# Optimization experiments

Hardware: AMD Instinct MI355X
Metric: run time of the kernel (lower is better)

Reference implementation:

```python
"""Hybrid decoder trunk: 2 layers with Hymba-style parallel head groups.

Each layer (sandwich RMSNorm around both sub-layers):
  h = RMSNorm(x)
  proj = h @ W_in   (one combined projection; columns = [mixer A u|v, mixer B q|k|v])
  mixer A: chunked causal gMLP spatial gating, 4 channel groups of 128, own 128x128
           lower-triangular position-mixing matrix per group: u * (W_s LN(v) + b)
  mixer B: 8 heads (head_dim 64), partial rotary (first 16 dims, theta 5e5), each head
           evaluated under 3 causal dilated sliding-window patterns (128,1),(512,4),(2048,16)
           with strided key gathers; the 3 outputs are mixed with weights proportional to
           their softmax denominators (LongNet mixture of dilations)
  y = W_out [RMSNorm(A) ; RMSNorm(B)];  x = x + RMSNorm(y)
  channel mixer: up-proj -> causal depthwise conv (width 3) -> GeGLU -> down-proj;
  x = x + RMSNorm(ffn)
Input  x: (BATCH, SEQ, D_MODEL) float32; output: (BATCH, SEQ, D_MODEL).
"""
import jax, jax.numpy as jnp
from jax import lax

D_MODEL = 1024
BATCH = 8
SEQ = 4096
DEPTH = 2

MIX_WIDTH = D_MODEL
A_WIDTH = MIX_WIDTH // 2
A_GROUPS = 4
A_GROUP_DIM = A_WIDTH // A_GROUPS
CHUNK = 128
B_WIDTH = MIX_WIDTH - A_WIDTH
HEAD_DIM = 64
B_HEADS = B_WIDTH // HEAD_DIM
ROT_DIM = HEAD_DIM // 4
ROPE_THETA = 500000.0
DILATED_PATTERNS = ((128, 1), (512, 4), (2048, 16))
IN_COLS = 2 * A_WIDTH + 3 * B_WIDTH
D_FF = 4 * D_MODEL
CONV_WIDTH = 3
EPS = 1e-6
NEG_INF = -1e30


def rmsnorm(x, g):
    xf = x.astype(jnp.float32)
    y = xf * lax.rsqrt(jnp.mean(xf * xf, axis=-1, keepdims=True) + EPS)
    return (y * g.astype(jnp.float32)).astype(x.dtype)


def layernorm(x, g, b):
    xf = x.astype(jnp.float32)
    mu = jnp.mean(xf, axis=-1, keepdims=True)
    xc = xf - mu
    y = xc * lax.rsqrt(jnp.mean(xc * xc, axis=-1, keepdims=True) + EPS)
    return (y * g.astype(jnp.float32) + b.astype(jnp.float32)).astype(x.dtype)


def partial_rope(x):
    s = x.shape[1]
    half = ROT_DIM // 2
    inv = ROPE_THETA ** (-jnp.arange(0, ROT_DIM, 2, dtype=jnp.float32) / ROT_DIM)
    ang = jnp.arange(s, dtype=jnp.float32)[:, None] * inv[None, :]
    cos = jnp.cos(ang)[None, :, None, :]
    sin = jnp.sin(ang)[None, :, None, :]
    xf = x.astype(jnp.float32)
    x1, x2 = xf[..., :half], xf[..., half:ROT_DIM]
    out = jnp.concatenate([x1 * cos - x2 * sin, x2 * cos + x1 * sin, xf[..., ROT_DIM:]], axis=-1)
    return out.astype(x.dtype)


def dilated_branch(q, k, v, window, dilation):
    """Causal dilated sliding window: query t attends t, t-d, ..., t-window.
    Keys are gathered by stride (residue classes mod d), then a banded block
    pattern (current + previous block of `band` positions) is applied.
    Returns output (B, S, H, Dh) float32 and log-sum-exp (B, S, H) float32."""
    bsz, s, h, dh = q.shape
    band = window // dilation
    n = s // dilation
    nb = -(-n // band)
    pad = nb * band - n

    def to_blocks(t):
        t = t.reshape(bsz, n, dilation, h, dh).transpose(0, 2, 1, 3, 4)
        t = jnp.pad(t, ((0, 0), (0, 0), (0, pad), (0, 0), (0, 0)))
        return t.reshape(bsz, dilation, nb, band, h, dh)

    def with_prev(t):
        prev = jnp.pad(t[:, :, :-1], ((0, 0), (0, 0), (1, 0), (0, 0), (0, 0), (0, 0)))
        return jnp.concatenate([prev, t], axis=3)

    qb = to_blocks(q)
    kc = with_prev(to_blocks(k))
    vc = with_prev(to_blocks(v))
    scores = jnp.einsum('brnqhd,brnkhd->brnhqk', qb, kc).astype(jnp.float32) * (dh ** -0.5)
    qi = jnp.arange(band)[:, None]
    kj = jnp.arange(2 * band)[None, :]
    dist = qi + band - kj
    blk = jnp.arange(nb)[:, None, None]
    valid = (dist >= 0) & (dist <= band) & (blk * band + kj - band >= 0)
    scores = jnp.where(valid[None, None, :, None], scores, NEG_INF)
    m = jnp.max(scores, axis=-1, keepdims=True)
    p = jnp.exp(scores - m)
    l = jnp.sum(p, axis=-1, keepdims=True)
    o = jnp.einsum('brnhqk,brnkhd->brnqhd', p.astype(v.dtype), vc).astype(jnp.float32)
    l_t = l[..., 0].transpose(0, 1, 2, 4, 3)
    lse = (m[..., 0] + jnp.log(l[..., 0])).transpose(0, 1, 2, 4, 3)
    o = o / l_t[..., None]
    o = o.reshape(bsz, dilation, nb * band, h, dh)[:, :, :n]
    o = o.transpose(0, 2, 1, 3, 4).reshape(bsz, s, h, dh)
    lse = lse.reshape(bsz, dilation, nb * band, h)[:, :, :n]
    lse = lse.transpose(0, 2, 1, 3).reshape(bsz, s, h)
    return o, lse


def mixer_spatial_gating(za, v_norm_g, v_norm_b, w_spatial, b_spatial):
    bsz, s, _ = za.shape
    za = jax.nn.gelu(za, approximate=False)
    u, va = za[..., :A_WIDTH], za[..., A_WIDTH:]
    va = layernorm(va, v_norm_g, v_norm_b)
    vch = va.reshape(bsz, s // CHUNK, CHUNK, A_GROUPS, A_GROUP_DIM)
    ws = w_spatial * jnp.tril(jnp.ones((CHUNK, CHUNK), dtype=w_spatial.dtype))
    sg = jnp.einsum('gpq,bnqgc->bnpgc', ws, vch) + b_spatial.T[None, None, :, :, None]
    return u * sg.reshape(bsz, s, A_WIDTH)


def mixer_dilated_attention(zb):
    bsz, s, _ = zb.shape
    qkv = zb.reshape(bsz, s, 3, B_HEADS, HEAD_DIM)
    q = partial_rope(qkv[:, :, 0])
    k = partial_rope(qkv[:, :, 1])
    v = qkv[:, :, 2]
    outs, lses = zip(*[dilated_branch(q, k, v, w, d) for (w, d) in DILATED_PATTERNS])
    alpha = jax.nn.softmax(jnp.stack(lses, axis=0), axis=0)
    o = jnp.sum(alpha[..., None] * jnp.stack(outs, axis=0), axis=0)
    return o.reshape(bsz, s, B_WIDTH).astype(zb.dtype)


def conv_ffn(h, w_up, conv_w, conv_b, w_down):
    s = h.shape[1]
    up = jnp.einsum('bsd,df->bsf', h, w_up)
    up_pad = jnp.pad(up, ((0, 0), (CONV_WIDTH - 1, 0), (0, 0)))
    conv = conv_b + sum(conv_w[i] * up_pad[:, i:i + s] for i in range(CONV_WIDTH))
    gate, val = conv[..., :D_FF], conv[..., D_FF:]
    y = jax.nn.gelu(gate, approximate=True) * val
    return jnp.einsum('bsf,fd->bsd', y, w_down)


def setup_inputs(seed: int = 0) -> dict:
    key = jax.random.key(seed)
    ks = jax.random.split(key, 18)
    f32 = jnp.float32

    def nrm(k, shape, scale):
        return jax.random.normal(k, shape, f32) * scale

    def gain(k, shape):
        return 1.0 + 0.05 * jax.random.normal(k, shape, f32)

    L = DEPTH
    return {
        'x': jax.random.normal(ks[0], (BATCH, SEQ, D_MODEL), f32),
        'pre_mix_norm': gain(ks[1], (L, D_MODEL)),
        'w_in': nrm(ks[2], (L, D_MODEL, IN_COLS), D_MODEL ** -0.5),
        'v_norm_g': gain(ks[3], (L, A_WIDTH)),
        'v_norm_b': nrm(ks[4], (L, A_WIDTH), 0.02),
        'w_spatial': nrm(ks[5], (L, A_GROUPS, CHUNK, CHUNK), CHUNK ** -0.5),
        'b_spatial': gain(ks[6], (L, A_GROUPS, CHUNK)),
        'out_norm_a': gain(ks[7], (L, A_WIDTH)),
        'out_norm_b': gain(ks[8], (L, B_WIDTH)),
        'w_out': nrm(ks[9], (L, MIX_WIDTH, D_MODEL), MIX_WIDTH ** -0.5),
        'post_mix_norm': gain(ks[10], (L, D_MODEL)),
        'pre_ffn_norm': gain(ks[11], (L, D_MODEL)),
        'w_up': nrm(ks[12], (L, D_MODEL, 2 * D_FF), D_MODEL ** -0.5),
        'conv_w': nrm(ks[13], (L, CONV_WIDTH, 2 * D_FF), CONV_WIDTH ** -0.5),
        'conv_b': nrm(ks[14], (L, 2 * D_FF), 0.02),
        'w_down': nrm(ks[15], (L, D_FF, D_MODEL), D_FF ** -0.5),
        'post_ffn_norm': gain(ks[16], (L, D_MODEL)),
    }


def reference(x, pre_mix_norm, w_in, v_norm_g, v_norm_b, w_spatial, b_spatial,
              out_norm_a, out_norm_b, w_out, post_mix_norm, pre_ffn_norm,
              w_up, conv_w, conv_b, w_down, post_ffn_norm):
    for l in range(DEPTH):
        h = rmsnorm(x, pre_mix_norm[l])
        proj = jnp.einsum('bsd,de->bse', h, w_in[l])
        o_a = mixer_spatial_gating(proj[..., :2 * A_WIDTH], v_norm_g[l], v_norm_b[l],
                                   w_spatial[l], b_spatial[l])
        o_b = mixer_dilated_attention(proj[..., 2 * A_WIDTH:])
        mixed = jnp.concatenate([rmsnorm(o_a, out_norm_a[l]), rmsnorm(o_b, out_norm_b[l])], axis=-1)
        y = jnp.einsum('bse,ed->bsd', mixed, w_out[l])
        x = x + rmsnorm(y, post_mix_norm[l])
        h = rmsnorm(x, pre_ffn_norm[l])
        f = conv_ffn(h, w_up[l], conv_w[l], conv_b[l], w_down[l])
        x = x + rmsnorm(f, post_ffn_norm[l])
    return x
```

## Files before the change

kernel.hip:

```cpp
#include <hip/hip_runtime.h>
#include <hip/hip_cooperative_groups.h>
#include <cstdio>
#include <cstdint>
namespace cg = cooperative_groups;
namespace pg8 {
#define PG8_LAS __attribute__((address_space(3)))
typedef unsigned short bf16_t;
typedef short bf16x8 __attribute__((ext_vector_type(8)));
typedef float f32x4 __attribute__((ext_vector_type(4)));
typedef unsigned u32x4 __attribute__((ext_vector_type(4)));
constexpr int BM = 256, BK = 64, HALF = 128, HTB = HALF * BK * 2  , STAGE_BYTES = 8 * HTB, NXCD = 8, WGM = 8;

__host__ __device__ __forceinline__ int lds_byte(int r, int c) { const int st = (r >> 4) * 2 + (c >> 5), rr = r & 15, cc = c & 31, ob = rr * 64 + cc * 2; return st * 1024 + (ob ^ (((ob >> 9) & 1) << 5)); }
__host__ __device__ __forceinline__ void stage_rc(int b, int& R, int& C) { const int st = b / 1024, sb = b % 1024, swz = sb ^ (((sb >> 9) & 1) << 5); R = (st >> 1) * 16 + swz / 64; C = (st & 1) * 32 + (swz % 64) / 2; }
__host__ __device__ __forceinline__ int perm32(int rho) { const int n = rho >> 4, i = rho & 15; return 8 * (i >> 2) + 4 * n + (i & 3); }

struct Unit { int pm, pn; };
struct Gemm { const bf16_t* A; const bf16_t* Bt; int M, N, K; };

struct StaticOrder {
    int nM, nN, nwg, G, c;
    __host__ __device__ void init(int M, int N, int G_, int c_) { nM = M / BM; nN = N / BM; nwg = nM * nN; G = G_; c = c_; }
    __host__ __device__ bool next(int i, Unit& u) const {
        const long L = (long)i * G + c; if (L >= nwg) return false;
        int wgid = (int)L; { const int q = nwg / NXCD, r = nwg % NXCD, xcd = wgid % NXCD, off = wgid / NXCD; wgid = (xcd < r ? xcd * (q + 1) : r * (q + 1) + (xcd - r) * q) + off; }
        const int nig = WGM * nN, gid = wgid / nig, fm = gid * WGM, gsz = (nM - fm) < WGM ? (nM - fm) : WGM;
        u.pm = fm + ((wgid % nig) % gsz); u.pn = (wgid % nig) / gsz; return true;
    }
    __device__ __forceinline__ void a_ready(const Unit&) const {}
    __device__ __forceinline__ void done(const Unit&) const {}
};

__device__ __forceinline__ unsigned cvt_pk_bf16(float lo, float hi) { unsigned r; asm volatile("v_cvt_pk_bf16_f32 %0, %1, %2" : "=v"(r) : "v"(lo), "v"(hi)); return r; }
typedef float f32x2 __attribute__((ext_vector_type(2)));
__device__ __forceinline__ f32x2 gelu_pk(f32x2 v) {
    const f32x2 av = __builtin_elementwise_abs(v), d = av * 0.2316418882f + 1.0f;
    f32x2 t; t.x = __builtin_amdgcn_rcpf(d.x); t.y = __builtin_amdgcn_rcpf(d.y);
    f32x2 q = t * 0.5307027145f + (-0.7265760135f); q = q * t + 0.7107068705f; q = q * t + (-0.142248368f); q = q * t + 0.127414796f; q = q * t;
    const f32x2 s = (v * v) * (-0.72134752044f);
    f32x2 e; e.x = __builtin_amdgcn_exp2f(s.x); e.y = __builtin_amdgcn_exp2f(s.y);
    const f32x2 m = v * (q * e), r = v - m;
    f32x2 o; o.x = v.x < 0.f ? m.x : r.x; o.y = v.y < 0.f ? m.y : r.y; return o;
}

template <int ACT  > struct EpiBf16 {
    static constexpr bool PERM = true, AFTER_DRAIN = false; static_assert(ACT == 0 || ACT == 1, "EpiBf16: ACT is 0 (none) or 1 (gelu_pk)");
    bf16_t* O; int ldc; const float* bias; int split_cols; size_t split_stride; float scale0;
    __device__ __forceinline__ void operator()(const f32x4 (&acc)[2][2][4][2], const Unit& u, int wr, int wc, int fr, int fq) const {
        const int row0 = u.pm * BM + wr * 64 + fr; int colt = u.pn * BM; bf16_t* base = O;
        float sc = 1.f; if (split_cols) { const int t = colt / split_cols; base += (size_t)t * split_stride; colt -= t * split_cols; if (t == 0) sc = scale0; }
        const int col0 = colt + wc * 32 + 8 * fq, bcol0 = u.pn * BM + wc * 32 + 8 * fq;
        f32x4 bv[2][2];
#pragma unroll
        for (int bj = 0; bj < 2; ++bj)
#pragma unroll
            for (int n = 0; n < 2; ++n) bv[bj][n] = bias ? *(const f32x4*)(bias + bcol0 + bj * HALF + 4 * n) : (f32x4){0.f, 0.f, 0.f, 0.f};
#pragma unroll
        for (int ai = 0; ai < 2; ++ai)
#pragma unroll
            for (int m = 0; m < 4; ++m) { bf16_t* rowp = base + (size_t)(row0 + ai * HALF + m * 16) * ldc + col0;
#pragma unroll
                for (int bj = 0; bj < 2; ++bj) { f32x4 v0 = acc[ai][bj][m][0] + bv[bj][0], v1 = acc[ai][bj][m][1] + bv[bj][1];
                    if (ACT == 1) { f32x2 a = gelu_pk((f32x2){v0[0], v0[1]}), b = gelu_pk((f32x2){v0[2], v0[3]}), c = gelu_pk((f32x2){v1[0], v1[1]}), d = gelu_pk((f32x2){v1[2], v1[3]});
                        v0 = (f32x4){a.x, a.y, b.x, b.y}; v1 = (f32x4){c.x, c.y, d.x, d.y}; }
                    v0 = v0 * sc; v1 = v1 * sc; u32x4 w; w.x = cvt_pk_bf16(v0[0], v0[1]); w.y = cvt_pk_bf16(v0[2], v0[3]); w.z = cvt_pk_bf16(v1[0], v1[1]); w.w = cvt_pk_bf16(v1[2], v1[3]);
                    *(u32x4*)(rowp + bj * HALF) = w; } }
    }
};

__device__ __forceinline__ float shx(float v, int m, int lane) { return __builtin_bit_cast(float, __builtin_amdgcn_ds_bpermute((lane ^ m) << 2, __builtin_bit_cast(int, v))); }
__device__ __forceinline__ float gelu_tanh_f(float x) {
    const float u = 0.7978845608028654f * (x + 0.044715f * x * x * x);
    const float e = __builtin_amdgcn_exp2f(-2.8853900817779268f * u);
    return x * __builtin_amdgcn_rcpf(1.0f + e);
}
struct EpiProj {
    static constexpr bool PERM = true, AFTER_DRAIN = false;
    bf16_t* O; const float* rope;
    __device__ __forceinline__ void operator()(const f32x4 (&acc)[2][2][4][2], const Unit& u, int wr, int wc, int fr, int fq) const {
        const int row0 = u.pm * BM + wr * 64 + fr; const int col0 = u.pn * BM + wc * 32 + 8 * fq;
        const int kind = u.pn < 4 ? 0 : (u.pn < 8 ? 1 : 2);
        const float qs = (u.pn < 6) ? 0.125f : 1.0f;
        const bool ropelane = ((wc & 1) == 0) && (fq < 2);
        const float sgn = (fq == 0) ? -1.0f : 1.0f;
#pragma unroll
        for (int ai = 0; ai < 2; ++ai)
#pragma unroll
// ... 161 lines not shown
    }
    for (;;) {
        const bool has_next = S.next(ui + 1, nxt);
        const char* nA = has_next ? (const char*)g.A + (size_t)nxt.pm * tstep : cA; const char* nB = has_next ? (const char*)g.Bt + (size_t)nxt.pn * tstep : cB;
        for (int t = 0; t < nt; t += 2) {
            const bool last = (t == nt - 2);
            const char* a1 = cA + (size_t)(t + 1) * kstep;
            const char* a2 = last ? nA : cA + (size_t)(t + 2) * kstep; const char* b2 = last ? nB : cB + (size_t)(t + 2) * kstep;
            const char* a3 = a2 + kstep; const char* b3 = b2 + kstep;
            if (last && has_next) S.a_ready(nxt);
            if constexpr (SP2) {
            PG8_LDB(B0, 0, 0); PG8_LDB(B1, 0, 1); PG8_SCHED; PG8_LDA(At, 0, 0); PG8_STAGE(PG8_SA(1, 1), a1 + hstep, voffA);
            PG8_WAIT_V(8); PG8_WAIT_L(0); PG8_BAR; PG8_MMA(0, 0, At, B0); PG8_MMA(0, 1, At, B1); PG8_BAR; PG8_SCHED;
            PG8_LDA(At, 0, 1); PG8_STAGE(PG8_SB(0, 0), b2, voffB); PG8_STAGE(PG8_SB(0, 1), b2 + hstep, voffB); PG8_STAGE(PG8_SA(0, 0), a2, voffA);
            PG8_WAIT_V(8); PG8_WAIT_L(0); PG8_BAR; PG8_MMA(1, 0, At, B0); PG8_MMA(1, 1, At, B1); PG8_BAR; PG8_SCHED;
            PG8_LDB(B0, 1, 0); PG8_LDB(B1, 1, 1); PG8_SCHED; PG8_LDA(At, 1, 0); PG8_STAGE(PG8_SA(0, 1), a2 + hstep, voffA);
            PG8_WAIT_V(8); PG8_WAIT_L(0); PG8_BAR; PG8_MMA(0, 0, At, B0); PG8_MMA(0, 1, At, B1); PG8_BAR; PG8_SCHED;
            PG8_LDA(At, 1, 1); PG8_STAGE(PG8_SB(1, 0), b3, voffB); PG8_STAGE(PG8_SB(1, 1), b3 + hstep, voffB); PG8_STAGE(PG8_SA(1, 0), a3, voffA);
            PG8_WAIT_V(8); PG8_WAIT_L(0); PG8_BAR; PG8_MMA(1, 0, At, B0); PG8_MMA(1, 1, At, B1); PG8_BAR; PG8_SCHED;
            } else {
            PG8_LDB(B0, 0, 0); PG8_SCHED; PG8_LDA(At, 0, 0); PG8_STAGE(PG8_SA(1, 1), a1 + hstep, voffA);
            PG8_WAIT_L(8); PG8_BAR; PG8_WAIT_L(0); PG8_MMA(0, 0, At, B0); PG8_BAR; PG8_SCHED;
            PG8_LDB(B1, 0, 1); PG8_STAGE(PG8_SB(0, 0), b2, voffB);
            PG8_BAR; PG8_WAIT_L(0); PG8_MMA(0, 1, At, B1); PG8_BAR;
            PG8_LDA(At, 0, 1); PG8_STAGE(PG8_SA(0, 0), a2, voffA);
            PG8_BAR; PG8_WAIT_L(0); PG8_MMA(1, 0, At, B0); PG8_BAR; PG8_SCHED;
            PG8_STAGE(PG8_SB(0, 1), b2 + hstep, voffB);
            PG8_WAIT_V(6); PG8_BAR; PG8_MMA(1, 1, At, B1); PG8_BAR;
            PG8_LDB(B0, 1, 0); PG8_SCHED; PG8_LDA(At, 1, 0); PG8_STAGE(PG8_SA(0, 1), a2 + hstep, voffA);
            PG8_WAIT_L(8); PG8_BAR; PG8_WAIT_L(0); PG8_MMA(0, 0, At, B0); PG8_BAR; PG8_SCHED;
            PG8_LDB(B1, 1, 1); PG8_STAGE(PG8_SB(1, 0), b3, voffB);
            PG8_BAR; PG8_WAIT_L(0); PG8_MMA(0, 1, At, B1); PG8_BAR;
            PG8_LDA(At, 1, 1); PG8_STAGE(PG8_SA(1, 0), a3, voffA);
            PG8_BAR; PG8_WAIT_L(0); PG8_MMA(1, 0, At, B0); PG8_BAR; PG8_SCHED;
            PG8_STAGE(PG8_SB(1, 1), b3 + hstep, voffB);
            PG8_WAIT_V(6); PG8_BAR; PG8_MMA(1, 1, At, B1); PG8_BAR;
            }
        }
        if constexpr (ALIGN_EPI) { if (wr == 0) PG8_BAR; }
        if constexpr (!Epi::AFTER_DRAIN) { E(acc, cur, wr, wc, fr, fq); S.done(cur); }
        if (!has_next) break;
#pragma unroll
        for (int a = 0; a < 2; ++a)
#pragma unroll
            for (int b = 0; b < 2; ++b)
#pragma unroll
                for (int m = 0; m < 4; ++m)
#pragma unroll
                    for (int n = 0; n < 2; ++n) acc[a][b][m][n] = (f32x4){0.f, 0.f, 0.f, 0.f};
        cur = nxt; cA = nA; cB = nB; ++ui;
        if constexpr (ALIGN_EPI) { if (wr == 1) PG8_BAR; }
    }
    PG8_WAIT_V(0);
    if constexpr (!ALIGN_EPI) { if (wr == 0) PG8_BAR; }
    PG8_BAR;
    if constexpr (Epi::AFTER_DRAIN) { E.fused(acc, cur, wr, wc, fr, fq, lds, wid, lane); S.done(cur); }
#undef PG8_SA
#undef PG8_SB
#undef PG8_STAGE
#undef PG8_LDA
#undef PG8_LDB
#undef PG8_MMA
#undef PG8_WAIT_V
#undef PG8_WAIT_L
#undef PG8_BAR
#undef PG8_SCHED
}
}

constexpr int NWAVES = 8, NTHR = NWAVES * 64;
constexpr int BATCH = 8, SEQ = 4096, DM = 1024, TOK = BATCH * SEQ, INC = 2560, AW = 512, DFF = 4096, NLAYER = 2;
constexpr float EPS = 1e-6f;
constexpr size_t MiB = 1u << 20;
constexpr size_t WS_WIN = 1 * MiB, WS_WOUT = 11 * MiB, WS_WUP = 15 * MiB, WS_WDN = 47 * MiB, WS_ROPE = 63 * MiB;
constexpr size_t WS_HB = 64 * MiB;
constexpr size_t WS_HID = 128 * MiB;
constexpr size_t WS_PROJ = 128 * MiB;
constexpr size_t WS_OP = 288 * MiB;
constexpr size_t WS_Y1 = 128 * MiB;
constexpr size_t WS_MIXED = 384 * MiB;
constexpr size_t WS_Y2 = 384 * MiB;
constexpr size_t WS_LSE = 448 * MiB;
constexpr size_t WS_END = 452 * MiB;
constexpr int LDS_BYTES = 147456;
constexpr int BND_OFF = 131072;

#define LAS __attribute__((address_space(3)))
#define KAS __attribute__((address_space(4)))
typedef unsigned short bf16;
typedef unsigned u32x4 __attribute__((ext_vector_type(4)));
typedef unsigned u32x2 __attribute__((ext_vector_type(2)));
typedef float f32x4 __attribute__((ext_vector_type(4)));
typedef short bf16x8 __attribute__((ext_vector_type(8)));
typedef short bf16x4 __attribute__((ext_vector_type(4)));

__device__ __forceinline__ float bflo(unsigned w) { return __builtin_bit_cast(float, w << 16); }
__device__ __forceinline__ float bfhi(unsigned w) { return __builtin_bit_cast(float, w & 0xffff0000u); }
__device__ __forceinline__ unsigned pk2(float lo, float hi) { return pg8::cvt_pk_bf16(lo, hi); }
__device__ __forceinline__ float wave_sum(float v, int lane) {
#pragma unroll
    for (int o = 1; o < 64; o <<= 1) v += pg8::shx(v, o, lane);
    return v;
}
__device__ __forceinline__ float dot4(f32x4 a) { return (a[0] * a[0] + a[1] * a[1]) + (a[2] * a[2] + a[3] * a[3]); }
#define WG_BARRIER() do { asm volatile("s_waitcnt vmcnt(0) lgkmcnt(0)" ::: "memory"); __builtin_amdgcn_s_barrier(); asm volatile("" ::: "memory"); } while (0)

__device__ __forceinline__ void transpose_item(const float* W, int K, int N, bf16* WT, int k0, int n0, int drow0, LAS float* scr, int lane) {
#pragma unroll 8
    for (int i = 0; i < 32; ++i) { const int kk = 2 * i + (lane >> 5); scr[kk * 33 + (lane & 31)] = W[(size_t)(k0 + kk) * N + n0 + (lane & 31)]; }
    asm volatile("s_waitcnt lgkmcnt(0)" ::: "memory");
    const int c = lane & 7;
#pragma unroll
    for (int j = 0; j < 4; ++j) { const int n = (lane >> 3) + 8 * j; const LAS float* s = scr + (8 * c) * 33 + n;
        u32x4 o; o.x = pk2(s[0 * 33], s[1 * 33]); o.y = pk2(s[2 * 33], s[3 * 33]); o.z = pk2(s[4 * 33], s[5 * 33]); o.w = pk2(s[6 * 33], s[7 * 33]);
        *(u32x4*)(WT + (size_t)(drow0 + n) * K + k0 + 8 * c) = o; }
    asm volatile("s_waitcnt lgkmcnt(0)" ::: "memory");
}
__device__ __forceinline__ void rms_row_to_bf16(const float* xrow, const float* g, bf16* orow, int lane) {
    const f32x4* xr = (const f32x4*)xrow + lane; const f32x4* gr = (const f32x4*)g + lane;
    f32x4 v[4]; float s = 0.f;
#pragma unroll
    for (int j = 0; j < 4; ++j) { v[j] = xr[64 * j]; s += dot4(v[j]); }
    const float rstd = 1.0f / sqrtf(wave_sum(s, lane) * (1.0f / DM) + EPS);
    u32x2* o8 = (u32x2*)orow + lane;
#pragma unroll
    for (int j = 0; j < 4; ++j) { const f32x4 gg = gr[64 * j]; const f32x4 y = v[j] * rstd * gg; u32x2 w; w.x = pk2(y[0], y[1]); w.y = pk2(y[2], y[3]); o8[64 * j] = w; }
}
struct Args { const float* in[17]; float* out; unsigned char* ws; int ph_lo, ph_hi; };
__device__ __forceinline__ void prologue(const float* x, const float* g0, const float* w_in, const float* w_out, const float* w_up, const float* w_dn, unsigned char* ws_, LAS unsigned char* lds, int gw, int NGW, int wave, int lane) {
    LAS float* scr = (LAS float*)(lds + wave * 16384);
    constexpr int I_IN = 16 * 80, I_OUT = 16 * 32, I_UP = 16 * 256, I_DN = 64 * 32, I_L = I_IN + I_OUT + I_UP + I_DN;
    for (int it = gw; it < NLAYER * I_L; it += NGW) {
        const int l = it / I_L; int r = it % I_L;
        if (r < I_IN) { const int nb = r % 80, kb = r / 80;
            transpose_item(w_in + (size_t)l * DM * INC, DM, INC, (bf16*)(ws_ + WS_WIN) + (size_t)l * INC * DM, 64 * kb, 32 * nb, 32 * nb, scr, lane); continue; }
        r -= I_IN;
        if (r < I_OUT) { const int nb = r % 32, kb = r / 32;
            transpose_item(w_out + (size_t)l * DM * DM, DM, DM, (bf16*)(ws_ + WS_WOUT) + (size_t)l * DM * DM, 64 * kb, 32 * nb, 32 * nb, scr, lane); continue; }
        r -= I_OUT;
        if (r < I_UP) { const int nb = r % 256, kb = r / 256; const int n0 = 32 * nb; const int f0 = n0 & 4095;
            const int drow0 = (f0 >> 7) * 256 + (n0 >= 4096 ? 128 : 0) + (f0 & 127);
            transpose_item(w_up + (size_t)l * DM * 2 * DFF, DM, 2 * DFF, (bf16*)(ws_ + WS_WUP) + (size_t)l * 2 * DFF * DM, 64 * kb, n0, drow0, scr, lane); continue; }
        r -= I_UP;
        { const int nb = r % 32, kb = r / 32;
            transpose_item(w_dn + (size_t)l * DFF * DM, DFF, DM, (bf16*)(ws_ + WS_WDN) + (size_t)l * DM * DFF, 64 * kb, 32 * nb, 32 * nb, scr, lane); }
    }
    for (int m = gw; m < TOK; m += NGW) rms_row_to_bf16(x + (size_t)m * DM, g0, (bf16*)(ws_ + WS_HB) + (size_t)m * DM, lane);
    float* rope = (float*)(ws_ + WS_ROPE);
    for (int e = gw * 64 + lane; e < SEQ * 8; e += NGW * 64) { const int s = e >> 3, i = e & 7;
        const float inv = i == 0 ? 1.0f : i == 1 ? 0.19392274f : i == 2 ? 0.03760603f : i == 3 ? 0.0072926646f : i == 4 ? 0.0014142136f : i == 5 ? 0.0002742482f : i == 6 ? 5.3182957e-05f : 1.0313385e-05f;
        const float ang = (float)s * inv;
        const float chi = 0.15915494f, clo = 6.4206382e-09f;
        const float hi = ang * chi; const float lo = __builtin_fmaf(ang, chi, -hi) + ang * clo;
        float fr_ = __builtin_amdgcn_fractf(hi) + lo;
        rope[s * 16 + i] = __builtin_amdgcn_cosf(fr_); rope[s * 16 + 8 + i] = __builtin_amdgcn_sinf(fr_); }
}

__device__ __forceinline__ void mixA_chunk(LAS unsigned char* lds, int chunk, const bf16* PROJ, const float* vg, const float* vb, const float* wsp, const float* bsp, const float* ga,
                                           bf16* MIXED, int tid, int wid, int lane) {
    LAS bf16* wsL = (LAS bf16*)lds;
    LAS bf16* vnT = (LAS bf16*)(lds + 34816);
    LAS float* stat = (LAS float*)(lds + 69632);
    const int t0 = chunk * 128, fr = lane & 15, fq = lane >> 4;
    WG_BARRIER();
    for (int i = 0; i < 16; ++i) { const int tk = 16 * wid + i;
        const u32x4 raw = *(const u32x4*)(PROJ + (size_t)(t0 + tk) * INC + 512 + 8 * lane);
        float x[8]; x[0] = bflo(raw.x); x[1] = bfhi(raw.x); x[2] = bflo(raw.y); x[3] = bfhi(raw.y); x[4] = bflo(raw.z); x[5] = bfhi(raw.z); x[6] = bflo(raw.w); x[7] = bfhi(raw.w);
        float s = 0.f;
// ... 86 lines not shown
        const bf16x8 x0 = *(const LAS bf16x8*)(KL + (16 * kb + fr) * 72 + 8 * fq), x1 = *(const LAS bf16x8*)(KL + (16 * kb + fr) * 72 + 32 + 8 * fq);
        f32x4 a = {0.f, 0.f, 0.f, 0.f};
        a = __builtin_amdgcn_mfma_f32_16x16x32_bf16(x0, q0, a, 0, 0, 0); a = __builtin_amdgcn_mfma_f32_16x16x32_bf16(x1, q1, a, 0, 0, 0); s[kbi] = a; }
    float mx = -3.0e38f;
#pragma unroll
    for (int kbi = 0; kbi < 9; ++kbi) {
        const bool blk_ok = (qb > 0) || (wid + kbi >= 8);
#pragma unroll
        for (int e = 0; e < 4; ++e) { const int c = 4 * fq + e;
            bool valid = blk_ok;
            if (kbi == 0) valid = valid && (c >= fr);
            if (kbi == 8) valid = valid && (c <= fr);
            const float v = valid ? s[kbi][e] : -1.0e30f; s[kbi][e] = v; mx = fmaxf(mx, v); }
    }
    mx = fmaxf(mx, pg8::shx(mx, 16, lane)); mx = fmaxf(mx, pg8::shx(mx, 32, lane));
    float l = 0.f; u32x2 pk[10];
#pragma unroll
    for (int kbi = 0; kbi < 9; ++kbi) { float pe[4];
#pragma unroll
        for (int e = 0; e < 4; ++e) { pe[e] = __builtin_amdgcn_exp2f((s[kbi][e] - mx) * 1.4426950408889634f); l += pe[e]; }
        pk[kbi].x = pk2(pe[0], pe[1]); pk[kbi].y = pk2(pe[2], pe[3]); }
    pk[9].x = 0u; pk[9].y = 0u;
    l += pg8::shx(l, 16, lane); l += pg8::shx(l, 32, lane);
    f32x4 oacc[4];
#pragma unroll
    for (int db = 0; db < 4; ++db) oacc[db] = (f32x4){0.f, 0.f, 0.f, 0.f};
#pragma unroll
    for (int pp = 0; pp < 5; ++pp) { const int kbA = wid + 2 * pp; int kbB = kbA + 1; kbB = kbB > 15 ? 15 : kbB;
        u32x4 yy; yy.x = pk[2 * pp].x; yy.y = pk[2 * pp].y; yy.z = pk[2 * pp + 1].x; yy.w = pk[2 * pp + 1].y;
        const bf16x8 yf = __builtin_bit_cast(bf16x8, yy);
#pragma unroll
        for (int db = 0; db < 4; ++db) { const u32x2 xa = *(const LAS u32x2*)(VT + (16 * db + fr) * 264 + 16 * kbA + 4 * fq), xb = *(const LAS u32x2*)(VT + (16 * db + fr) * 264 + 16 * kbB + 4 * fq);
            u32x4 xx; xx.x = xa.x; xx.y = xa.y; xx.z = xb.x; xx.w = xb.y;
            oacc[db] = __builtin_amdgcn_mfma_f32_16x16x32_bf16(__builtin_bit_cast(bf16x8, xx), yf, oacc[db], 0, 0, 0); } }
    const float inv = 1.0f / l;
    bf16* orow = OP + ((size_t)pat * TOK + t) * AW + h * 64 + 4 * fq;
#pragma unroll
    for (int db = 0; db < 4; ++db) { const f32x4 o = oacc[db] * inv; u32x2 w; w.x = pk2(o[0], o[1]); w.y = pk2(o[2], o[3]); *(u32x2*)(orow + 16 * db) = w; }
    if (fq == 0) LSE[((size_t)pat * TOK + t) * 8 + h] = mx + logf(l);
}

__device__ __forceinline__ void combine_rows(const bf16* OP, const float* LSE, const float* gb, bf16* MIXED, int gw, int NGW, int lane) {
    const f32x4 g0 = *(const f32x4*)(gb + 8 * lane), g1 = *(const f32x4*)(gb + 8 * lane + 4);
    for (int t = gw; t < TOK; t += NGW) {
        const int h = lane >> 3; float ls[3]; u32x4 raw[3];
#pragma unroll
        for (int p = 0; p < 3; ++p) { ls[p] = LSE[((size_t)p * TOK + t) * 8 + h]; raw[p] = *(const u32x4*)(OP + ((size_t)p * TOK + t) * AW + 8 * lane); }
        const float mx = fmaxf(ls[0], fmaxf(ls[1], ls[2]));
        float a[3]; float sum = 0.f;
#pragma unroll
        for (int p = 0; p < 3; ++p) { a[p] = __expf(ls[p] - mx); sum += a[p]; }
        const float inv = 1.0f / sum; float o[8];
#pragma unroll
        for (int e = 0; e < 8; ++e) o[e] = 0.f;
#pragma unroll
        for (int p = 0; p < 3; ++p) { const float w = a[p] * inv;
            o[0] += w * bflo(raw[p].x); o[1] += w * bfhi(raw[p].x); o[2] += w * bflo(raw[p].y); o[3] += w * bfhi(raw[p].y);
            o[4] += w * bflo(raw[p].z); o[5] += w * bfhi(raw[p].z); o[6] += w * bflo(raw[p].w); o[7] += w * bfhi(raw[p].w); }
        float ss = 0.f;
#pragma unroll
        for (int e = 0; e < 8; ++e) ss += o[e] * o[e];
        const float rs = 1.0f / sqrtf(wave_sum(ss, lane) * (1.0f / AW) + EPS);
        u32x4 w; w.x = pk2(o[0] * rs * g0[0], o[1] * rs * g0[1]); w.y = pk2(o[2] * rs * g0[2], o[3] * rs * g0[3]); w.z = pk2(o[4] * rs * g1[0], o[5] * rs * g1[1]); w.w = pk2(o[6] * rs * g1[2], o[7] * rs * g1[3]);
        *(u32x4*)(MIXED + (size_t)t * DM + 512 + 8 * lane) = w;
    }
}

__device__ __forceinline__ void residual_rows(const bf16* Y, const float* xin, float* xout, const float* g_post, const float* g_next, bf16* HB, int gw, int NGW, int lane) {
    for (int t = gw; t < TOK; t += NGW) {
        const u32x2* yr = (const u32x2*)(Y + (size_t)t * DM) + lane; const f32x4* xr = (const f32x4*)(xin + (size_t)t * DM) + lane;
        f32x4 yv[4], xv[4]; float s = 0.f;
#pragma unroll
        for (int j = 0; j < 4; ++j) { const u32x2 w = yr[64 * j]; xv[j] = xr[64 * j]; yv[j][0] = bflo(w.x); yv[j][1] = bfhi(w.x); yv[j][2] = bflo(w.y); yv[j][3] = bfhi(w.y); s += dot4(yv[j]); }
        const float ry = 1.0f / sqrtf(wave_sum(s, lane) * (1.0f / DM) + EPS); float s2 = 0.f;
        f32x4* xo = (f32x4*)(xout + (size_t)t * DM) + lane;
#pragma unroll
        for (int j = 0; j < 4; ++j) { const f32x4 gp = ((const f32x4*)g_post)[lane + 64 * j]; xv[j] = xv[j] + yv[j] * ry * gp; s2 += dot4(xv[j]); xo[64 * j] = xv[j]; }
        if (g_next) { const float rx = 1.0f / sqrtf(wave_sum(s2, lane) * (1.0f / DM) + EPS); u32x2* ho = (u32x2*)(HB + (size_t)t * DM) + lane;
#pragma unroll
            for (int j = 0; j < 4; ++j) { const f32x4 gn = ((const f32x4*)g_next)[lane + 64 * j]; const f32x4 hv = xv[j] * rx * gn; u32x2 w; w.x = pk2(hv[0], hv[1]); w.y = pk2(hv[2], hv[3]); ho[64 * j] = w; } }
    }
}

constexpr int N_PHASES = 1 + 8 * NLAYER;
__global__ void __launch_bounds__(NTHR) fwd_megakernel(Args args) {
    extern __shared__ __attribute__((aligned(16))) unsigned char lds_raw[];
    LAS unsigned char* lds = (LAS unsigned char*)lds_raw;
    cg::grid_group grid = cg::this_grid();
    const int lo = args.ph_lo, hi = args.ph_hi;
    for (int ph = lo; ph < hi; ++ph) {
        int tid = threadIdx.x; asm volatile("" : "+v"(tid));
        int bx = blockIdx.x, G = gridDim.x; asm volatile("" : "+s"(bx), "+s"(G));
        const int lane = tid & 63, wave = __builtin_amdgcn_readfirstlane(tid >> 6);
        const int gw = bx * NWAVES + wave, NGW = G * NWAVES;
        const KAS unsigned char* kp = (const KAS unsigned char*)__builtin_amdgcn_kernarg_segment_ptr();
        asm volatile("" : "+s"(kp));
#define ARG_IN(i) (*(const float* const KAS*)(kp + 8 * (i)))
        float* const a_out = *(float* const KAS*)(kp + 136);
        unsigned char* const ws = *(unsigned char* const KAS*)(kp + 144);
        bf16* HB = (bf16*)(ws + WS_HB); bf16* PROJ = (bf16*)(ws + WS_PROJ); bf16* OPb = (bf16*)(ws + WS_OP); bf16* MIXED = (bf16*)(ws + WS_MIXED);
        bf16* Y1 = (bf16*)(ws + WS_Y1); bf16* Y2 = (bf16*)(ws + WS_Y2); bf16* HID = (bf16*)(ws + WS_HID); float* LSE = (float*)(ws + WS_LSE);
        const float* rope = (const float*)(ws + WS_ROPE);
        if (ph == 0) { prologue(ARG_IN(0), ARG_IN(1), ARG_IN(2), ARG_IN(9), ARG_IN(12), ARG_IN(15), ws, lds, gw, NGW, wave, lane); }
        else {
            const int l = (ph - 1) >> 3, k = (ph - 1) & 7;
            if (k == 0 || k == 3 || k == 5 || k == 6) {
                pg8::Gemm g; pg8::AnyOrder S; pg8::EpiAny E; E.bnd = (LAS float*)(lds + BND_OFF); E.a0 = nullptr; E.a1 = nullptr;
                S.mode = 0; S.uo.G = G; S.uo.c = bx;
                if (k == 0) {
                    g = pg8::Gemm{HB, (const bf16*)(ws + WS_WIN) + (size_t)l * INC * DM, TOK, INC, DM}; S.so.init(TOK, INC, G, bx); E.kind = 0; E.O = PROJ; E.a0 = rope;
                } else if (k == 3) {
                    g = pg8::Gemm{MIXED, (const bf16*)(ws + WS_WOUT) + (size_t)l * DM * DM, TOK, DM, DM}; S.so.init(TOK, DM, G, bx); E.kind = 1; E.O = Y1;
                } else if (k == 5) {
                    g = pg8::Gemm{HB, (const bf16*)(ws + WS_WUP) + (size_t)l * 2 * DFF * DM, TOK, 2 * DFF, DM}; S.so.init(TOK, 2 * DFF, G, bx); S.mode = 1; E.kind = 2; E.O = HID;
                    E.a0 = ARG_IN(13) + (size_t)l * 3 * 2 * DFF; E.a1 = ARG_IN(14) + (size_t)l * 2 * DFF;
                } else {
                    g = pg8::Gemm{HID, (const bf16*)(ws + WS_WDN) + (size_t)l * DM * DFF, TOK, DM, DFF}; S.so.init(TOK, DM, G, bx); E.kind = 1; E.O = Y2;
                }
                pg8::gemm_phase<pg8::EpiAny, pg8::AnyOrder, true, true>(lds, g, S, E, tid);
            } else if (k == 1) {
                for (int c = bx; c < TOK / 128; c += G)
                    mixA_chunk(lds, c, PROJ, ARG_IN(3) + l * AW, ARG_IN(4) + l * AW, ARG_IN(5) + (size_t)l * 4 * 128 * 128, ARG_IN(6) + l * 4 * 128, ARG_IN(7) + l * AW, MIXED, tid, wave, lane);
                constexpr int NITEM = BATCH * 8 * 96; const int per = (NITEM + G - 1) / G;
                for (int it = bx * per; it < (bx + 1) * per && it < NITEM; ++it) attn_item(lds, it, PROJ, OPb, LSE, tid, wave, lane);
            } else if (k == 2) {
                combine_rows(OPb, LSE, ARG_IN(8) + l * AW, MIXED, gw, NGW, lane);
            } else {
                const bool a = (k == 4);
                const float* xin = (a && l == 0) ? ARG_IN(0) : a_out;
                const float* gpost = (a ? ARG_IN(10) : ARG_IN(16)) + l * DM;
                const float* gnext = a ? ARG_IN(11) + l * DM : ((l + 1 < NLAYER) ? ARG_IN(1) + (l + 1) * DM : nullptr);
                residual_rows(a ? Y1 : Y2, xin, a_out, gpost, gnext, HB, gw, NGW, lane);
            }
        }
        if (ph + 1 < hi) grid.sync();
    }
}

extern "C" void kernel_launch(void* const* d_in, const int* in_sizes, int n_in, void* d_out, int out_size, void* d_ws, size_t ws_size, hipStream_t stream) {
    static int grid = 0;
    if (grid == 0) {
        int dev = 0, cus = 0, per_cu = 0;
        if (n_in != 17 || out_size != TOK * DM || ws_size < WS_END) { fprintf(stderr, "kernel_launch: unexpected shapes (n_in %d, out %d, ws %zu)\n", n_in, out_size, ws_size); grid = -1; return; }
        hipGetDevice(&dev); hipDeviceGetAttribute(&cus, hipDeviceAttributeMultiprocessorCount, dev);
        if (hipFuncSetAttribute((const void*)fwd_megakernel, hipFuncAttributeMaxDynamicSharedMemorySize, LDS_BYTES) != hipSuccess) { fprintf(stderr, "kernel_launch: hipFuncSetAttribute failed\n"); grid = -1; return; }
        if (hipOccupancyMaxActiveBlocksPerMultiprocessor(&per_cu, (const void*)fwd_megakernel, NTHR, LDS_BYTES) != hipSuccess || per_cu < 1) { fprintf(stderr, "kernel_launch: occupancy query says %d\n", per_cu); per_cu = 1; }
        (void)hipGetLastError();
        grid = cus * per_cu;
        fprintf(stderr, "kernel_launch: grid %d (cus %d x %d)\n", grid, cus, per_cu);
    }
    if (grid < 0) return;
    Args a{};
    for (int i = 0; i < 17; ++i) a.in[i] = (const float*)d_in[i];
    a.out = (float*)d_out; a.ws = (unsigned char*)d_ws; a.ph_lo = 0; a.ph_hi = N_PHASES;
    void* kargs[] = {&a};
    hipError_t e = hipLaunchCooperativeKernel((const void*)fwd_megakernel, dim3(grid), dim3(NTHR), kargs, LDS_BYTES, stream);
    if (e != hipSuccess) fprintf(stderr, "kernel_launch: cooperative launch failed: %s (grid %d)\n", hipGetErrorString(e), grid);
}
```

Measured before the change: 3.377 ms.

## Replace cooperative grid sync with hierarchical per-XCD atomic barrier

Swaps grid.sync() between megakernel phases for a custom two-level barrier. Blocks first count in per-XCD atomic counters, then one leader per XCD joins a top-level counter, with spin-waits, sleeps and a timeout escape. The aim is to cut the cost of cross-die grid synchronisation over the 16 phase boundaries. It adds a memset of the barrier words before each launch, a small LDS scratch area, and compile-time PROBE_DBL switches that repeat phases for timing. The risks are subtle memory-ordering bugs and a silent exit from the barrier on timeout.

```diff
diff --git a/kernel.hip b/kernel.hip
--- a/kernel.hip
+++ b/kernel.hip
@@ -3,6 +3,9 @@
 #include <cstdio>
 #include <cstdint>
 namespace cg = cooperative_groups;
+#ifndef PROBE_DBL
+#define PROBE_DBL 0
+#endif
 namespace pg8 {
 #define PG8_LAS __attribute__((address_space(3)))
 typedef unsigned short bf16_t;
@@ -330,8 +333,8 @@
 constexpr size_t WS_Y2 = 384 * MiB;
 constexpr size_t WS_LSE = 448 * MiB;
 constexpr size_t WS_END = 452 * MiB;
-constexpr int LDS_BYTES = 147456;
-constexpr int BND_OFF = 131072;
+constexpr int LDS_BYTES = 147456 + 64;
+constexpr int BND_OFF = 131072, MISC_OFF = 147456;
 
 #define LAS __attribute__((address_space(3)))
 #define KAS __attribute__((address_space(4)))
@@ -584,12 +587,84 @@
     }
 }
 
+#define GAS __attribute__((address_space(1)))
+#define XB_TMO      128
+#define XB_XCNT(j)  (256  + 64 * (j))
+#define XB_XSUB(j)  (1280 + 64 * (j))
+#define XB_XGEN(j)  (2304 + 64 * (j))
+#define XB_TOP      3328
+#define XB_TOPGEN   3392
+#define XCD_BAR_WORDS 3456
+#define XB_SPIN_CAP (1u << 18)
+
+__device__ __forceinline__ unsigned xb_ld(unsigned* p)              { return __hip_atomic_load(p, __ATOMIC_RELAXED, __HIP_MEMORY_SCOPE_AGENT); }
+__device__ __forceinline__ unsigned xb_add(unsigned* p, unsigned v) { return __hip_atomic_fetch_add(p, v, __ATOMIC_RELAXED, __HIP_MEMORY_SCOPE_AGENT); }
+__device__ __forceinline__ unsigned xb_xcc_id() { return (unsigned)__builtin_amdgcn_s_getreg((3 << 11) | 20) & 0xFu; }
+#define XB_SPIN(cond, bar) do { unsigned _sp = 0; while (cond) { __builtin_amdgcn_s_sleep(1); \
+    if ((++_sp & 255u) == 0u) { if (xb_ld(&(bar)[XB_TMO])) break; if (_sp > XB_SPIN_CAP) { atomicAdd(&(bar)[XB_TMO], 1u); break; } } } } while (0)
+
+struct XcdBarrier {
+    unsigned* bar; unsigned x;
+    volatile LAS unsigned* st;
+};
+
+__device__ __forceinline__ XcdBarrier xcd_barrier_post(unsigned* bar, volatile LAS unsigned* st) {
+    XcdBarrier b; b.bar = bar; b.x = xb_xcc_id(); b.st = st;
+    if (threadIdx.x == 0) (void)xb_add(&bar[XB_XCNT(b.x)], 1u);
+    return b;
+}
+__device__ __forceinline__ void xcd_barrier_complete(unsigned* bar, unsigned x, unsigned& nloc, unsigned& nx) {
+    const unsigned G = gridDim.x * gridDim.y * gridDim.z;
+    unsigned sum, cnt, mine, sp = 0u;
+    for (;;) {
+        sum = 0u; cnt = 0u; mine = 0u;
+#pragma unroll
+        for (unsigned j = 0; j < 16; ++j) { const unsigned c = xb_ld(&bar[XB_XCNT(j)]); sum += c; cnt += (c > 0u) ? 1u : 0u; mine = (j == x) ? c : mine; }
+        if (sum == G) break;
+        __builtin_amdgcn_s_sleep(1);
+        if ((++sp & 255u) == 0u) { if (xb_ld(&bar[XB_TMO])) break; if (sp > XB_SPIN_CAP) { atomicAdd(&bar[XB_TMO], 1u); break; } }
+    }
+    nloc = mine > 0u ? mine : 1u; nx = cnt > 0u ? cnt : 1u;
+}
+
+__device__ __forceinline__ void xcd_barrier(const XcdBarrier& b) {
+    asm volatile("s_waitcnt vmcnt(0)" ::: "memory");
+    __syncthreads();
+    if (threadIdx.x == 0) {
+        unsigned* bar = b.bar;
+        __builtin_amdgcn_s_waitcnt(0);
+        unsigned nloc = b.st[0], nx = b.st[1];
+        if (nloc == 0u) { xcd_barrier_complete(bar, b.x, nloc, nx); b.st[0] = nloc; b.st[1] = nx; }
+        const unsigned old = xb_add(&bar[XB_XSUB(b.x)], 1u);
+        const unsigned gen = old / nloc;
+        if (old + 1u == (gen + 1u) * nloc) {
+            __builtin_amdgcn_fence(__ATOMIC_RELEASE, "agent");
+            asm volatile("s_waitcnt vmcnt(0)" ::: "memory");
+            const unsigned og = xb_add(&bar[XB_TOP], 1u);
+            const unsigned tg = og / nx;
+            if (og + 1u == (tg + 1u) * nx) xb_add(&bar[XB_TOPGEN], 1u);
+            else XB_SPIN(xb_ld(&bar[XB_TOPGEN]) == tg, bar);
+            __builtin_amdgcn_fence(__ATOMIC_ACQUIRE, "agent");
+            xb_add(&bar[XB_XGEN(b.x)], 1u);
+            asm volatile("s_waitcnt vmcnt(0)" ::: "memory");
+        } else {
+            XB_SPIN(xb_ld(&bar[XB_XGEN(b.x)]) == gen, bar);
+            __builtin_amdgcn_fence(__ATOMIC_ACQUIRE, "agent");
+            asm volatile("s_waitcnt vmcnt(0)" ::: "memory");
+        }
+    }
+    __syncthreads();
+}
+
 constexpr int N_PHASES = 1 + 8 * NLAYER;
 __global__ void __launch_bounds__(NTHR) fwd_megakernel(Args args) {
     extern __shared__ __attribute__((aligned(16))) unsigned char lds_raw[];
     LAS unsigned char* lds = (LAS unsigned char*)lds_raw;
     cg::grid_group grid = cg::this_grid();
     const int lo = args.ph_lo, hi = args.ph_hi;
+    if (threadIdx.x < 16) ((LAS unsigned*)(lds + MISC_OFF))[threadIdx.x] = 0u;
+    __syncthreads();
+    const XcdBarrier xbar = xcd_barrier_post((unsigned*)args.ws, (volatile LAS unsigned*)(lds + MISC_OFF));
     for (int ph = lo; ph < hi; ++ph) {
         int tid = threadIdx.x; asm volatile("" : "+v"(tid));
         int bx = blockIdx.x, G = gridDim.x; asm volatile("" : "+s"(bx), "+s"(G));
@@ -603,7 +678,7 @@
         bf16* HB = (bf16*)(ws + WS_HB); bf16* PROJ = (bf16*)(ws + WS_PROJ); bf16* OPb = (bf16*)(ws + WS_OP); bf16* MIXED = (bf16*)(ws + WS_MIXED);
         bf16* Y1 = (bf16*)(ws + WS_Y1); bf16* Y2 = (bf16*)(ws + WS_Y2); bf16* HID = (bf16*)(ws + WS_HID); float* LSE = (float*)(ws + WS_LSE);
         const float* rope = (const float*)(ws + WS_ROPE);
-        if (ph == 0) { prologue(ARG_IN(0), ARG_IN(1), ARG_IN(2), ARG_IN(9), ARG_IN(12), ARG_IN(15), ws, lds, gw, NGW, wave, lane); }
+        if (ph == 0) { for (int rep = 0; rep < ((PROBE_DBL & 16) ? 2 : 1); ++rep) prologue(ARG_IN(0), ARG_IN(1), ARG_IN(2), ARG_IN(9), ARG_IN(12), ARG_IN(15), ws, lds, gw, NGW, wave, lane); }
         else {
             const int l = (ph - 1) >> 3, k = (ph - 1) & 7;
             if (k == 0 || k == 3 || k == 5 || k == 6) {
@@ -619,23 +694,26 @@
                 } else {
                     g = pg8::Gemm{HID, (const bf16*)(ws + WS_WDN) + (size_t)l * DM * DFF, TOK, DM, DFF}; S.so.init(TOK, DM, G, bx); E.kind = 1; E.O = Y2;
                 }
-                pg8::gemm_phase<pg8::EpiAny, pg8::AnyOrder, true, true>(lds, g, S, E, tid);
+                for (int rep = 0; rep < ((PROBE_DBL & 2) ? 2 : 1); ++rep) pg8::gemm_phase<pg8::EpiAny, pg8::AnyOrder, true, true>(lds, g, S, E, tid);
             } else if (k == 1) {
+                for (int rep = 0; rep < ((PROBE_DBL & 4) ? 2 : 1); ++rep)
                 for (int c = bx; c < TOK / 128; c += G)
                     mixA_chunk(lds, c, PROJ, ARG_IN(3) + l * AW, ARG_IN(4) + l * AW, ARG_IN(5) + (size_t)l * 4 * 128 * 128, ARG_IN(6) + l * 4 * 128, ARG_IN(7) + l * AW, MIXED, tid, wave, lane);
                 constexpr int NITEM = BATCH * 8 * 96; const int per = (NITEM + G - 1) / G;
+                for (int rep = 0; rep < ((PROBE_DBL & 1) ? 2 : 1); ++rep)
                 for (int it = bx * per; it < (bx + 1) * per && it < NITEM; ++it) attn_item(lds, it, PROJ, OPb, LSE, tid, wave, lane);
             } else if (k == 2) {
-                combine_rows(OPb, LSE, ARG_IN(8) + l * AW, MIXED, gw, NGW, lane);
+                for (int rep = 0; rep < ((PROBE_DBL & 8) ? 2 : 1); ++rep) combine_rows(OPb, LSE, ARG_IN(8) + l * AW, MIXED, gw, NGW, lane);
             } else {
                 const bool a = (k == 4);
                 const float* xin = (a && l == 0) ? ARG_IN(0) : a_out;
                 const float* gpost = (a ? ARG_IN(10) : ARG_IN(16)) + l * DM;
                 const float* gnext = a ? ARG_IN(11) + l * DM : ((l + 1 < NLAYER) ? ARG_IN(1) + (l + 1) * DM : nullptr);
+                if (PROBE_DBL & 64) residual_rows(a ? Y1 : Y2, xin, (float*)(ws + 192 * MiB), gpost, gnext, (bf16*)(ws + 320 * MiB), gw, NGW, lane);
                 residual_rows(a ? Y1 : Y2, xin, a_out, gpost, gnext, HB, gw, NGW, lane);
             }
         }
-        if (ph + 1 < hi) grid.sync();
+        if (ph + 1 < hi) { if (ph == lo) grid.sync(); else xcd_barrier(xbar); if (PROBE_DBL & 32) xcd_barrier(xbar); }
     }
 }
 
@@ -652,6 +730,7 @@
         fprintf(stderr, "kernel_launch: grid %d (cus %d x %d)\n", grid, cus, per_cu);
     }
     if (grid < 0) return;
+    if (hipMemsetAsync(d_ws, 0, 16384, stream) != hipSuccess) { fprintf(stderr, "kernel_launch: memset of the barrier words failed\n"); return; }
     Args a{};
     for (int i = 0; i < 17; ++i) a.in[i] = (const float*)d_in[i];
     a.out = (float*)d_out; a.ws = (unsigned char*)d_ws; a.ph_lo = 0; a.ph_hi = N_PHASES;
```

Result: faster. 3.070 ms (-9.1%).
